# Optimization experiments

Hardware: AMD Instinct MI355X
Metric: run time of the kernel (lower is better)

The kernel has to match this reference:

```python
import math
import jax, jax.numpy as jnp
from jax import lax

D_MODEL = 2048
BATCH = 16
SEQ = 256
DEPTH = 2
DEC_BATCH = 4
DEC_SEQ = 1024

GRID_W = 64
D_MIX = D_MODEL
D_RWKV = D_MIX // 2
D_HYENA = D_MIX - D_RWKV
HEAD_DIM = 64
N_HEADS = D_RWKV // HEAD_DIM
LORA_W = 64
LORA_A = 64
LORA_G = 160
D_FF = 4 * D_MODEL
FILT_BANDS = 16
FILT_EMB = 1 + 2 * FILT_BANDS
FILT_HIDDEN = 64
HYENA_ORDER = 2
N_DIR = 2
N_CONV = 3 * D_RWKV + 3 * D_HYENA
D_IN = N_CONV + LORA_W + LORA_A + LORA_G
ALPHA = (2 * DEPTH) ** 0.25
BETA = (8 * DEPTH) ** -0.25
LN_EPS = 1e-5
GN_EPS = 64e-5
FILT_TARGET = 1e-2
FAST_DECAY_PCT = 0.3
SLOW_DECAY_PCT = 1.5
DECAY_SCALE = math.exp(-0.5)


def layer_norm(x, g=None, b=None, eps=LN_EPS):
    xf = x.astype(jnp.float32)
    mu = jnp.mean(xf, axis=-1, keepdims=True)
    var = jnp.mean(jnp.square(xf - mu), axis=-1, keepdims=True)
    y = (xf - mu) * lax.rsqrt(var + eps)
    if g is not None:
        y = y * g.astype(jnp.float32) + b.astype(jnp.float32)
    return y.astype(x.dtype)


def short_conv(u, w, on_grid):
    bsz, seq, ch = u.shape
    if on_grid:
        rows = seq // GRID_W
        y = lax.conv_general_dilated(
            u.reshape(bsz, rows, GRID_W, ch), w[:, :, None, :].astype(u.dtype),
            window_strides=(1, 1), padding='SAME',
            dimension_numbers=('NHWC', 'HWIO', 'NHWC'), feature_group_count=ch)
        return y.reshape(bsz, seq, ch)
    wr = w[1].astype(u.dtype)
    up = jnp.pad(u, ((0, 0), (1, 1), (0, 0)))
    return up[:, :-2] * wr[0] + up[:, 1:-1] * wr[1] + up[:, 2:] * wr[2]


def wkv_scan(s0, r, w, k, v, kk, iclr, reverse):
    b = kk * iclr

    def step(S, inp):
        r_t, w_t, k_t, v_t, kk_t, b_t = inp
        sa = jnp.einsum('bhvk,bhk->bhv', S, kk_t)
        S = S * w_t[:, :, None, :] - sa[..., None] * b_t[:, :, None, :] + v_t[..., None] * k_t[:, :, None, :]
        o_t = jnp.einsum('bhvk,bhk->bhv', S, r_t)
        return S, o_t

    xs = tuple(jnp.moveaxis(t, 1, 0) for t in (r, w, k, v, kk, b))
    S, o = lax.scan(step, s0, xs, reverse=reverse)
    return S, jnp.moveaxis(o, 0, 1)


def rwkv_mixer(r, k, v, xw, xa, xg, p, s0):
    bsz, seq, _ = r.shape

    def heads(t):
        return t.reshape(bsz, seq, N_HEADS, HEAD_DIM)

    kk = heads(k * p['k_k'].astype(jnp.float32))
    kk = kk * lax.rsqrt(jnp.sum(kk * kk, axis=-1, keepdims=True) + 1e-12)
    g = jax.nn.sigmoid(xg) @ p['g_up'].astype(jnp.float32)
    rh, vh = heads(r), heads(v)
    r_k = p['r_k'].astype(jnp.float32)
    outs, states, bonus = [], [], []
    for d in range(N_DIR):
        logw = -DECAY_SCALE * jax.nn.sigmoid(p['w0'][d].astype(jnp.float32) + jnp.tanh(xw) @ p['w_up'][d].astype(jnp.float32))
        iclr = jax.nn.sigmoid(p['a0'][d].astype(jnp.float32) + xa @ p['a_up'][d].astype(jnp.float32))
        kd = heads(k * (1.0 + (iclr - 1.0) * p['k_a'].astype(jnp.float32)))
        S, o = wkv_scan(s0[:, d].astype(jnp.float32), rh, heads(jnp.exp(logw)), kd, vh, kk, heads(iclr), reverse=(d == 1))
        outs.append(o)
        states.append(S)
        bonus.append(jnp.sum(rh * kd * r_k, axis=-1, keepdims=True) * vh)
    o = outs[0] + outs[1]
    mu = jnp.mean(o, axis=-1, keepdims=True)
    var = jnp.mean(jnp.square(o - mu), axis=-1, keepdims=True)
    o = ((o - mu) * lax.rsqrt(var + GN_EPS)).reshape(bsz, seq, D_RWKV)
    o = o * p['ln_g'].astype(jnp.float32) + p['ln_b'].astype(jnp.float32)
    o = (o + (bonus[0] + bonus[1]).reshape(bsz, seq, D_RWKV)) * g
    return o, jnp.stack(states, axis=1)


def hyena_filters(seq, p):
    t = jnp.linspace(0.0, 1.0, seq, dtype=jnp.float32)[:, None]
    w = (2.0 * math.pi / seq) * jnp.arange(seq, dtype=jnp.float32)[:, None]
    f = jnp.linspace(1e-4, FILT_BANDS - 1, FILT_BANDS, dtype=jnp.float32)[None, :]
    z = jnp.concatenate([t, jnp.cos(f * w), -jnp.sin(f * w)], axis=-1)
    freq = p['filt_freq'].astype(jnp.float32)
    h = jnp.sin(freq[0] * (z @ p['filt_w1'].astype(jnp.float32) + p['filt_b1'].astype(jnp.float32)))
    h = jnp.sin(freq[1] * (h @ p['filt_w2'].astype(jnp.float32) + p['filt_b2'].astype(jnp.float32)))
    h = (h @ p['filt_w3'].astype(jnp.float32)).reshape(seq, HYENA_ORDER, N_DIR, D_HYENA)
    max_decay = math.log(FILT_TARGET) / FAST_DECAY_PCT
    min_decay = math.log(FILT_TARGET) / SLOW_DECAY_PCT
    deltas = jnp.abs(jnp.linspace(min_decay, max_decay, D_HYENA, dtype=jnp.float32))
    h = h * jnp.exp(-t * deltas)[:, None, None, :]
    return h / jnp.sum(jnp.abs(h), axis=(0, 2), keepdims=True)


def fft_long_conv(u, h_f, h_b, bias):
    seq, ch = h_f.shape
    k2 = jnp.concatenate([h_f, jnp.zeros((1, ch), jnp.float32), h_b[1:][::-1]], axis=0)
    y = jnp.fft.irfft(jnp.fft.rfft(u, n=2 * seq, axis=1) * jnp.fft.rfft(k2, axis=0)[None], n=2 * seq, axis=1)[:, :seq]
    return y + u * bias


def hyena_mixer(v, x1, x2, p):
    h = hyena_filters(v.shape[1], p)
    bias = p['hyena_bias'].astype(jnp.float32)
    z = x1 * fft_long_conv(v, h[:, 0, 0], h[:, 0, 1], bias[0])
    return x2 * fft_long_conv(z, h[:, 1, 0], h[:, 1, 1], bias[1])


def trunk_layer(x, cond, p, s0, on_grid):
    mod = (jax.nn.silu(cond) @ p['w_ada'] + p['b_ada'])[:, None, :]
    sh1, sc1, g1, sh2, sc2, g2 = jnp.split(mod, 6, axis=-1)
    h = layer_norm(x) * (1.0 + sc1) + sh1
    proj = h @ p['w_in']
    cv = short_conv(proj[..., :N_CONV], p['conv_w'], on_grid).astype(jnp.float32)
    r = cv[..., 0:D_RWKV]
    k = cv[..., D_RWKV:2 * D_RWKV]
    v = cv[..., 2 * D_RWKV:3 * D_RWKV]
    o3 = 3 * D_RWKV
    hv = cv[..., o3:o3 + D_HYENA]
    hx1 = cv[..., o3 + D_HYENA:o3 + 2 * D_HYENA]
    hx2 = cv[..., o3 + 2 * D_HYENA:o3 + 3 * D_HYENA]
    lo = proj[..., N_CONV:].astype(jnp.float32)
    xw = lo[..., :LORA_W]
    xa = lo[..., LORA_W:LORA_W + LORA_A]
    xg = lo[..., LORA_W + LORA_A:]
    a_out, S = rwkv_mixer(r, k, v, xw, xa, xg, p, s0)
    b_out = hyena_mixer(hv, hx1, hx2, p)
    mix = jnp.concatenate([a_out, b_out], axis=-1).astype(x.dtype) @ p['w_out']
    x = layer_norm(ALPHA * x + g1 * mix, p['ln1_g'], p['ln1_b'])
    h = layer_norm(x) * (1.0 + sc2) + sh2
    ff = jnp.square(jax.nn.relu(h @ p['mlp_w1'])) @ p['mlp_w2']
    x = layer_norm(ALPHA * x + g2 * ff, p['ln2_g'], p['ln2_b'])
    return x, S


def setup_inputs(seed: int = 0) -> dict:
    key = jax.random.key(seed)
    ks = jax.random.split(key, 40)

    def nrm(i, shape, scale):
        return scale * jax.random.normal(ks[i], shape, jnp.float32)

    col_scale = jnp.ones((D_IN,), jnp.float32)
    col_scale = col_scale.at[2 * D_RWKV:3 * D_RWKV].set(BETA).at[3 * D_RWKV:3 * D_RWKV + D_HYENA].set(BETA)
    w_in = nrm(7, (DEPTH, D_MODEL, D_IN), D_MODEL ** -0.5) * col_scale
    conv_w = nrm(8, (DEPTH, 3, 3, N_CONV), 0.2).at[:, 1, 1, :].add(1.0)
    return {
        'x_prompt': nrm(0, (BATCH, SEQ, D_MODEL), 1.0),
        'x_sample': nrm(1, (DEC_BATCH, DEC_SEQ, D_MODEL), 1.0),
        'c': nrm(2, (DEC_BATCH, D_MODEL), 1.0),
        'state_rwkv': nrm(3, (DEC_BATCH, DEPTH, N_DIR, N_HEADS, HEAD_DIM, HEAD_DIM), 0.3),
        'c_ctx': nrm(4, (D_MODEL,), 1.0),
        'w_ada': nrm(5, (DEPTH, D_MODEL, 6 * D_MODEL), 0.5 * D_MODEL ** -0.5),
        'b_ada': nrm(6, (DEPTH, 6 * D_MODEL), 0.02),
        'w_in': w_in,
        'conv_w': conv_w,
        'lora_w_up': nrm(9, (DEPTH, N_DIR, LORA_W, D_RWKV), 0.1),
        'lora_w0': nrm(10, (DEPTH, N_DIR, D_RWKV), 1.0),
        'lora_a_up': nrm(11, (DEPTH, N_DIR, LORA_A, D_RWKV), 0.5 * LORA_A ** -0.5),
        'lora_a0': nrm(12, (DEPTH, N_DIR, D_RWKV), 0.5),
        'lora_g_up': nrm(13, (DEPTH, LORA_G, D_RWKV), LORA_G ** -0.5),
        'rwkv_k_k': 0.85 + nrm(14, (DEPTH, D_RWKV), 0.1),
        'rwkv_k_a': 1.0 + nrm(15, (DEPTH, D_RWKV), 0.1),
        'rwkv_r_k': nrm(16, (DEPTH, N_HEADS, HEAD_DIM), 0.1),
        'rwkv_ln_g': 1.0 + nrm(17, (DEPTH, D_RWKV), 0.1),
        'rwkv_ln_b': nrm(18, (DEPTH, D_RWKV), 0.02),
        'filt_w1': nrm(19, (DEPTH, FILT_EMB, FILT_HIDDEN), FILT_EMB ** -0.5),
        'filt_b1': nrm(20, (DEPTH, FILT_HIDDEN), 0.1),
        'filt_w2': nrm(21, (DEPTH, FILT_HIDDEN, FILT_HIDDEN), FILT_HIDDEN ** -0.5),
        'filt_b2': nrm(22, (DEPTH, FILT_HIDDEN), 0.1),
        'filt_w3': nrm(23, (DEPTH, FILT_HIDDEN, HYENA_ORDER * N_DIR * D_HYENA), FILT_HIDDEN ** -0.5),
        'filt_freq': 1.0 + nrm(24, (DEPTH, 2, FILT_HIDDEN), 0.1),
        'hyena_bias': nrm(25, (DEPTH, HYENA_ORDER, D_HYENA), 0.5),
        'w_out': nrm(26, (DEPTH, D_MIX, D_MODEL), BETA * D_MIX ** -0.5),
        'ln1_g': 1.0 + nrm(27, (DEPTH, D_MODEL), 0.1),
        'ln1_b': nrm(28, (DEPTH, D_MODEL), 0.02),
        'ln2_g': 1.0 + nrm(29, (DEPTH, D_MODEL), 0.1),
        'ln2_b': nrm(30, (DEPTH, D_MODEL), 0.02),
        'mlp_w1': nrm(31, (DEPTH, D_MODEL, D_FF), D_MODEL ** -0.5),
        'mlp_w2': nrm(32, (DEPTH, D_FF, D_MODEL), BETA * D_FF ** -0.5),
    }


def reference(x_prompt, x_sample, c, state_rwkv, c_ctx, w_ada, b_ada, w_in, conv_w,
              lora_w_up, lora_w0, lora_a_up, lora_a0, lora_g_up, rwkv_k_k, rwkv_k_a, rwkv_r_k,
              rwkv_ln_g, rwkv_ln_b, filt_w1, filt_b1, filt_w2, filt_b2, filt_w3, filt_freq,
              hyena_bias, w_out, ln1_g, ln1_b, ln2_g, ln2_b, mlp_w1, mlp_w2):
    xp, xs = x_prompt, x_sample
    n_ctx_req = x_prompt.shape[0]
    ctx_states = []
    for i in range(DEPTH):
        p = {
            'w_ada': w_ada[i], 'b_ada': b_ada[i], 'w_in': w_in[i], 'conv_w': conv_w[i],
            'w_up': lora_w_up[i], 'w0': lora_w0[i], 'a_up': lora_a_up[i], 'a0': lora_a0[i],
            'g_up': lora_g_up[i], 'k_k': rwkv_k_k[i], 'k_a': rwkv_k_a[i], 'r_k': rwkv_r_k[i],
            'ln_g': rwkv_ln_g[i], 'ln_b': rwkv_ln_b[i],
            'filt_w1': filt_w1[i], 'filt_b1': filt_b1[i], 'filt_w2': filt_w2[i], 'filt_b2': filt_b2[i],
            'filt_w3': filt_w3[i], 'filt_freq': filt_freq[i], 'hyena_bias': hyena_bias[i],
            'w_out': w_out[i], 'ln1_g': ln1_g[i], 'ln1_b': ln1_b[i], 'ln2_g': ln2_g[i], 'ln2_b': ln2_b[i],
            'mlp_w1': mlp_w1[i], 'mlp_w2': mlp_w2[i],
        }
        s_zero = jnp.zeros((n_ctx_req, N_DIR, N_HEADS, HEAD_DIM, HEAD_DIM), jnp.float32)
        xp, s_ctx = trunk_layer(xp, c_ctx[None, :], p, s_zero, on_grid=False)
        ctx_states.append(s_ctx)
# ... rest of the reference not shown
```

## Files before the change

### kernel.hip

```cpp
#include <hip/hip_runtime.h>
#include <hip/hip_cooperative_groups.h>
#include <cstdio>
#include <cstdint>
namespace cg = cooperative_groups;

namespace pg8 {
#define PG8_LAS __attribute__((address_space(3)))
typedef unsigned short bf16_t;
typedef short bf16x8 __attribute__((ext_vector_type(8)));
typedef float f32x4 __attribute__((ext_vector_type(4)));
typedef unsigned u32x4 __attribute__((ext_vector_type(4)));
constexpr int BM = 256, BK = 64, HALF = 128, HTB = HALF * BK * 2  , STAGE_BYTES = 8 * HTB, NXCD = 8, WGM = 8;

__host__ __device__ __forceinline__ int lds_byte(int r, int c) { const int st = (r >> 4) * 2 + (c >> 5), rr = r & 15, cc = c & 31, ob = rr * 64 + cc * 2; return st * 1024 + (ob ^ (((ob >> 9) & 1) << 5)); }
__host__ __device__ __forceinline__ void stage_rc(int b, int& R, int& C) { const int st = b / 1024, sb = b % 1024, swz = sb ^ (((sb >> 9) & 1) << 5); R = (st >> 1) * 16 + swz / 64; C = (st & 1) * 32 + (swz % 64) / 2; }
__host__ __device__ __forceinline__ int perm32(int rho) { const int n = rho >> 4, i = rho & 15; return 8 * (i >> 2) + 4 * n + (i & 3); }

struct Unit { int pm, pn; };
struct Gemm { const bf16_t* A; const bf16_t* Bt; int M, N, K; };

struct StaticOrder {
    int nM, nN, nwg, G, c;
    __host__ __device__ void init(int M, int N, int G_, int c_) { nM = M / BM; nN = N / BM; nwg = nM * nN; G = G_; c = c_; }
    __host__ __device__ bool next(int i, Unit& u) const {
        const long L = (long)i * G + c; if (L >= nwg) return false;
        int wgid = (int)L; { const int q = nwg / NXCD, r = nwg % NXCD, xcd = wgid % NXCD, off = wgid / NXCD; wgid = (xcd < r ? xcd * (q + 1) : r * (q + 1) + (xcd - r) * q) + off; }
        const int nig = WGM * nN, gid = wgid / nig, fm = gid * WGM, gsz = (nM - fm) < WGM ? (nM - fm) : WGM;
        u.pm = fm + ((wgid % nig) % gsz); u.pn = (wgid % nig) / gsz; return true;
    }
    __device__ __forceinline__ void a_ready(const Unit&) const {}
    __device__ __forceinline__ void done(const Unit&) const {}
};

typedef __bf16 bf16x2v __attribute__((ext_vector_type(2)));
typedef float f32x2v __attribute__((ext_vector_type(2)));
__device__ __forceinline__ unsigned cvt_pk_bf16(float lo, float hi) { const f32x2v v = {lo, hi}; const bf16x2v b = __builtin_convertvector(v, bf16x2v); return __builtin_bit_cast(unsigned, b); }
typedef float f32x2 __attribute__((ext_vector_type(2)));

__device__ __forceinline__ float sigm(float x) { return __builtin_amdgcn_rcpf(1.f + __expf(-x)); }
struct EpiProj {
    static constexpr bool PERM = false, AFTER_DRAIN = false;
    float* proj; bf16_t* lact;
    __device__ __forceinline__ void operator()(const f32x4 (&acc)[2][2][4][2], const Unit& u, int wr, int wc, int fr, int fq) const {
        const int row0 = u.pm * BM + wr * 64 + fr, col0 = u.pn * BM + wc * 32 + 4 * fq;
        if (u.pn < 24) {
#pragma unroll
            for (int ai = 0; ai < 2; ++ai)
#pragma unroll
                for (int m = 0; m < 4; ++m) { float* rowp = proj + (size_t)(row0 + ai * HALF + m * 16) * 6144 + col0;
#pragma unroll
                    for (int bj = 0; bj < 2; ++bj)
#pragma unroll
                        for (int n = 0; n < 2; ++n) *(f32x4*)(rowp + bj * HALF + n * 16) = acc[ai][bj][m][n]; }
        } else {
#pragma unroll
            for (int ai = 0; ai < 2; ++ai)
#pragma unroll
                for (int m = 0; m < 4; ++m) { bf16_t* rowp = lact + (size_t)(row0 + ai * HALF + m * 16) * 384;
#pragma unroll
                    for (int bj = 0; bj < 2; ++bj)
#pragma unroll
                        for (int n = 0; n < 2; ++n) {
                            const int cl = col0 - 6144 + bj * HALF + n * 16;
                            if (cl < 384) {
                                f32x4 v = acc[ai][bj][m][n];
                                if (cl < 64) { v[0] = tanhf(v[0]); v[1] = tanhf(v[1]); v[2] = tanhf(v[2]); v[3] = tanhf(v[3]); }
                                else if (cl < 128) { }
                                else if (cl < 288) { v[0] = sigm(v[0]); v[1] = sigm(v[1]); v[2] = sigm(v[2]); v[3] = sigm(v[3]); }
                                else { v = (f32x4){0.f, 0.f, 0.f, 0.f}; }
                                uint2 w; w.x = cvt_pk_bf16(v[0], v[1]); w.y = cvt_pk_bf16(v[2], v[3]);
                                *(uint2*)(rowp + cl) = w;
                            }
                        } }
        }
    }
};
struct EpiLora {
    static constexpr bool PERM = false, AFTER_DRAIN = false;
    float* arr0; size_t arr_stride;
    const float* w0; const float* a0;
    template <int MODE>
    __device__ __forceinline__ void body(const f32x4 (&acc)[2][2][4][2], float* base, const float* bptr, int row0, int col0, float bsc, bool isg) const {
#pragma unroll
        for (int ai = 0; ai < 2; ++ai)
#pragma unroll
            for (int m = 0; m < 4; ++m) { float* rowp = base + (size_t)(row0 + ai * HALF + m * 16) * 1024 + col0;
#pragma unroll
                for (int bj = 0; bj < 2; ++bj)
#pragma unroll
                    for (int n = 0; n < 2; ++n) {
                        f32x4 v = acc[ai][bj][m][n];
                        v = v + *(const f32x4*)(bptr + col0 + bj * HALF + n * 16) * bsc;
#pragma unroll
                        for (int e = 0; e < 4; ++e) { const float sg = sigm(v[e]); v[e] = MODE == 0 ? __expf(-0.6065306597126334f * sg) : (isg ? v[e] : sg); }
                        *(f32x4*)(rowp + bj * HALF + n * 16) = v;
                    } }
    }
    __device__ __forceinline__ void operator()(const f32x4 (&acc)[2][2][4][2], const Unit& u, int wr, int wc, int fr, int fq) const {
        const int which = u.pn >> 2;
        const int row0 = u.pm * BM + wr * 64 + fr, col0 = (u.pn & 3) * BM + wc * 32 + 4 * fq;
        float* base = arr0 + (size_t)which * arr_stride;
        if (which < 2) body<0>(acc, base, w0 + which * 1024, row0, col0, 1.f, false);
        else body<1>(acc, base, a0 + ((which - 2) & 1) * 1024, row0, col0, which < 4 ? 1.f : 0.f, which >= 4);
    }
};
struct EpiRes {
    static constexpr bool PERM = false, AFTER_DRAIN = false;
    float* X; const float* gate;
    float alpha;
    __device__ __forceinline__ void operator()(const f32x4 (&acc)[2][2][4][2], const Unit& u, int wr, int wc, int fr, int fq) const {
        const int row0 = u.pm * BM + wr * 64 + fr, col0 = u.pn * BM + wc * 32 + 4 * fq;
        const int bidx = u.pm < 16 ? 0 : 1 + ((u.pm - 16) >> 2);
        const float* gp = gate + (size_t)bidx * 12288 + col0;
        f32x4 gv[2][2];
#pragma unroll
        for (int bj = 0; bj < 2; ++bj)
// ... 115 lines not shown
            PG8_LDB(B1, 1, 1); PG8_STAGE(PG8_SB(1, 0), b3, voffB);
            PG8_BAR; PG8_WAIT_L(0); PG8_MMA(0, 1, At, B1); PG8_BAR;
            PG8_LDA(At, 1, 1); PG8_STAGE(PG8_SA(1, 0), a3, voffA);
            PG8_BAR; PG8_WAIT_L(0); PG8_MMA(1, 0, At, B0); PG8_BAR; PG8_SCHED;
            PG8_STAGE(PG8_SB(1, 1), b3 + hstep, voffB);
            PG8_WAIT_V(6); PG8_BAR; PG8_MMA(1, 1, At, B1); PG8_BAR;
            }
        }
        if constexpr (ALIGN_EPI) { if (wr == 0) PG8_BAR; }
        if constexpr (!Epi::AFTER_DRAIN) { int t2 = threadIdx.x; asm volatile("" : "+v"(t2)); const int fr2 = t2 & 15, fq2 = (t2 & 63) >> 4; E(acc, cur, wr, wc, fr2, fq2); S.done(cur); }
        if (!has_next) break;
#pragma unroll
        for (int a = 0; a < 2; ++a)
#pragma unroll
            for (int b = 0; b < 2; ++b)
#pragma unroll
                for (int m = 0; m < 4; ++m)
#pragma unroll
                    for (int n = 0; n < 2; ++n) acc[a][b][m][n] = (f32x4){0.f, 0.f, 0.f, 0.f};
        cur = nxt; cA = nA; cB = nB; ++ui;
        if constexpr (ALIGN_EPI) { if (wr == 1) PG8_BAR; }
    }
    PG8_WAIT_V(0);
    if constexpr (!ALIGN_EPI) { if (wr == 0) PG8_BAR; }
    PG8_BAR;
    if constexpr (Epi::AFTER_DRAIN) { E.fused(acc, cur, wr, wc, fr, fq, lds, wid, lane); S.done(cur); }
#undef PG8_SA
#undef PG8_SB
#undef PG8_STAGE
#undef PG8_LDA
#undef PG8_LDB
#undef PG8_MMA
#undef PG8_WAIT_V
#undef PG8_WAIT_L
#undef PG8_BAR
#undef PG8_SCHED
}
}

using f4 = pg8::f32x4;
typedef unsigned short bf16_t;
constexpr int NT = 512;
constexpr int M = 8192, D = 2048, DR = 1024, NPAD = 6656, DFF = 8192, KL = 384, NL = 5120;
constexpr int DEPTH = 2;
constexpr float ALPHA = 1.4142135623730951f;
constexpr float LN_EPS = 1e-5f, GN_EPS = 64e-5f;
constexpr int LDS_BYTES = 147456;

constexpr size_t al256(size_t x) { return (x + 255) & ~(size_t)255; }
constexpr size_t FILT_CTX_PER = (size_t)2 * 1024 * 528, FILT_LAT_PER = (size_t)2 * 1024 * 2064;
constexpr size_t WS_MOD = 16384;
constexpr size_t WS_FH2 = al256(WS_MOD + (size_t)2 * 5 * 12288 * 4);
constexpr size_t WS_FILT = al256(WS_FH2 + (size_t)2 * 1280 * 64 * 4);
constexpr size_t WS_WIN = al256(WS_FILT + 2 * (FILT_CTX_PER + FILT_LAT_PER) * 4);
constexpr size_t WS_WOUT = WS_WIN + (size_t)NPAD * D * 2;
constexpr size_t WS_W1 = WS_WOUT + (size_t)D * D * 2;
constexpr size_t WS_W2 = WS_W1 + (size_t)DFF * D * 2;
constexpr size_t WS_WL = WS_W2 + (size_t)D * DFF * 2;
constexpr size_t WS_H = WS_WL + (size_t)NL * KL * 2;
constexpr size_t WS_MIX = WS_H + (size_t)M * D * 2;
constexpr size_t WS_LACT = WS_MIX + (size_t)M * D * 2;
constexpr size_t WS_PROJ = WS_LACT + (size_t)M * KL * 2;
constexpr size_t WS_RW = WS_PROJ + (size_t)M * 6144 * 4;
constexpr size_t WS_HT = WS_RW + (size_t)9 * M * 1024 * 4;
constexpr size_t WS_FILTB = WS_HT + (size_t)3 * 1024 * M * 2;
constexpr size_t FILTB_CTX = (size_t)2 * 1024 * 520, FILTB_LAT = (size_t)2 * 1024 * 2056, FILTB_PER = FILTB_CTX + FILTB_LAT;
constexpr size_t WS_END = WS_FILTB + 2 * FILTB_PER * 2;
static_assert(WS_END <= (size_t)805306368, "workspace map too large");
constexpr size_t AS = (size_t)M * 1024;
constexpr size_t OUT_STATE = (size_t)16777216;

__device__ __forceinline__ int tid_l() { int t = threadIdx.x; asm volatile("" : "+v"(t)); return t; }
struct Params { const float* in[33]; float* out; unsigned char* ws; int ph_lo, ph_hi; };
typedef const __attribute__((address_space(4))) Params CParams;

__device__ __forceinline__ float wave_sum(float v) {
#pragma unroll
    for (int o = 1; o < 64; o <<= 1) v += __shfl_xor(v, o);
    return v;
}
typedef __bf16 bf16x2_t __attribute__((ext_vector_type(2)));
typedef float f32x2_t __attribute__((ext_vector_type(2)));
__device__ __forceinline__ unsigned pk2(float lo, float hi) { const f32x2_t v = {lo, hi}; const bf16x2_t b = __builtin_convertvector(v, bf16x2_t); return __builtin_bit_cast(unsigned, b); }
__device__ __forceinline__ bf16_t f2bf(float f) { unsigned u = __float_as_uint(f); u += 0x7FFFu + ((u >> 16) & 1u); return (bf16_t)(u >> 16); }
__device__ __forceinline__ float bf2f(unsigned short b) { return __uint_as_float(((unsigned)b) << 16); }
__device__ __forceinline__ float sigmf(float x) { return __builtin_amdgcn_rcpf(1.f + __expf(-x)); }

__device__ __forceinline__ void ph_mod(CParams& P, float* lds) {
    const int tid = tid_l();
    float* scond = lds;
    float* red = lds + 5 * 2048;
    const float* c = P.in[2]; const float* cctx = P.in[4];
    for (int i = tid; i < 5 * 2048; i += NT) { const int b = i >> 11, k = i & 2047; const float x = b == 0 ? cctx[k] : c[(b - 1) * 2048 + k]; scond[i] = x / (1.f + __expf(-x)); }
    __syncthreads();
    const float* w_ada = P.in[5]; const float* b_ada = P.in[6];
    float* mod = (float*)(P.ws + WS_MOD);
    const int kg = tid >> 5, c4 = tid & 31;
    for (int item = blockIdx.x; item < 192; item += gridDim.x) {
        const int l = item / 96, c0 = (item % 96) * 128;
        f4 acc[5];
#pragma unroll
        for (int b = 0; b < 5; ++b) acc[b] = (f4){0.f, 0.f, 0.f, 0.f};
        const float* wp = w_ada + ((size_t)l * 2048 + kg * 128) * 12288 + c0 + c4 * 4;
        const float* sc = scond + kg * 128;
#pragma unroll 8
        for (int k = 0; k < 128; ++k) {
            const f4 w = *(const f4*)(wp + (size_t)k * 12288);
#pragma unroll
            for (int b = 0; b < 5; ++b) acc[b] += w * sc[b * 2048 + k];
        }
#pragma unroll
        for (int b = 0; b < 5; ++b) *(f4*)(red + (kg * 5 + b) * 128 + c4 * 4) = acc[b];
        __syncthreads();
        for (int idx = tid; idx < 640; idx += NT) {
            const int b = idx >> 7, cc = idx & 127; float s = 0.f;
#pragma unroll
// ... 139 lines not shown
        row_pass4(src, dst, ag, ab, msh, msc, H + (size_t)m * 2048, lane);
    }
}

__device__ __forceinline__ void ph_filt_final(CParams& P, float* lds) {
    const int tid = tid_l(); const int cl = tid & 15, ps = tid >> 4;
    for (int it = blockIdx.x; it < 512; it += gridDim.x) {
        const int ss = it < 256 ? 1 : 0; const int item = it & 255;
        const int cgp = item & 63, o = (item >> 6) & 1, l = item >> 7;
        const int L = ss ? 1024 : 256, GRL = 2 * L + 8, RS = 2 * L + 1;
        float* buf = lds; float* red = lds + 16 * 2049; float* invs = red + 512;
        const int c = cgp * 16 + cl;
        const float* h2 = (const float*)(P.ws + WS_FH2) + ((size_t)l * 1280 + (ss ? 256 : 0)) * 64;
        const float* w3 = P.in[23] + (size_t)l * 64 * 4096;
        float wf[64], wb[64];
#pragma unroll
        for (int j = 0; j < 64; ++j) { wf[j] = w3[(size_t)j * 4096 + (o * 2 + 0) * 1024 + c]; wb[j] = w3[(size_t)j * 4096 + (o * 2 + 1) * 1024 + c]; }
        const float st = (float)c / 1023.f;
        const float delta = fabsf(-3.0701134573253943f * (1.f - st) + -15.350567286626972f * st);
        float asum = 0.f;
        for (int p = ps; p < L; p += 32) {
            const float* hp = h2 + (size_t)p * 64;
            float af = 0.f, ab = 0.f;
#pragma unroll
            for (int j4 = 0; j4 < 16; ++j4) { const f4 hv = *(const f4*)(hp + j4 * 4);
#pragma unroll
                for (int e = 0; e < 4; ++e) { af += hv[e] * wf[j4 * 4 + e]; ab += hv[e] * wb[j4 * 4 + e]; } }
            const float t = (float)p / (float)(L - 1);
            const float dec = expf(-t * delta);
            af *= dec; ab *= dec;
            asum += fabsf(af) + fabsf(ab);
            buf[cl * RS + (L - 1 - p)] = af;
            if (p > 0) buf[cl * RS + (L - 1 + p)] = ab;
        }
        red[ps * 16 + cl] = asum;
        __syncthreads();
        if (tid < 16) { float tot = 0.f;
#pragma unroll
            for (int g = 0; g < 32; ++g) tot += red[g * 16 + tid];
            invs[tid] = 1.f / tot; }
        __syncthreads();
        bf16_t* gr = (bf16_t*)(P.ws + WS_FILTB) + (size_t)l * FILTB_PER + (ss ? FILTB_CTX : 0) + ((size_t)o * 1024 + cgp * 16) * GRL;
        const int half = GRL / 2;
        for (int idx = tid; idx < 16 * half; idx += NT) {
            const int cc = idx / half, x = (idx % half) * 2;
            const float iv = invs[cc];
            const float v0 = x < 2 * L - 1 ? buf[cc * RS + x] * iv : 0.f, v1 = x + 1 < 2 * L - 1 ? buf[cc * RS + x + 1] * iv : 0.f;
            *(unsigned*)(gr + (size_t)cc * GRL + x) = pk2(v0, v1);
        }
        __syncthreads();
    }
}

template <bool LAT>
__device__ __forceinline__ void convprep_item(CParams& P, int l, float* tile, int ct, int m0, int lane, int wave) {
    constexpr int NR = LAT ? 3 : 1;
    const float* proj = (const float*)(P.ws + WS_PROJ);
    float* RW = (float*)(P.ws + WS_RW);
    const float* cw = P.in[8] + (size_t)l * 9 * 6144;
    const int c = ct * 64 + lane;
    float wgt[9];
#pragma unroll
    for (int q = 0; q < 9; ++q) wgt[q] = cw[q * 6144 + c];
    const int row = LAT ? (((m0 - 4096) & 1023) >> 6) : 0;
    const int p0 = LAT ? wave * 8 : (m0 & 255) + wave * 8;
    constexpr int PMAX = LAT ? 63 : 255;
    const float* pc = proj + (size_t)(m0 + wave * 8) * 6144 + c;
    float u[NR][10];
#pragma unroll
    for (int ry = 0; ry < NR; ++ry) {
        const int dy = LAT ? ry - 1 : 0;
        const bool rok = LAT ? (row + dy >= 0 && row + dy <= 15) : true;
#pragma unroll
        for (int xx = 0; xx < 10; ++xx) {
            const int pp = p0 + xx - 1;
            const bool ok = rok && pp >= 0 && pp <= PMAX;
            u[ry][xx] = ok ? pc[(ptrdiff_t)(dy * 64 + xx - 1) * 6144] : 0.f;
        }
    }
    float y[8];
#pragma unroll
    for (int i = 0; i < 8; ++i) {
        float a = 0.f;
#pragma unroll
        for (int ry = 0; ry < NR; ++ry)
#pragma unroll
            for (int dx = 0; dx < 3; ++dx) a += u[ry][i + dx] * wgt[(LAT ? ry : 1) * 3 + dx];
        y[i] = a;
    }
    if (ct < 48) {
        const int arr = ct >> 4; const int cc = (ct & 15) * 64 + lane;
        float* dst = RW + (size_t)arr * AS + (size_t)(m0 + wave * 8) * 1024 + cc;
#pragma unroll
        for (int i = 0; i < 8; ++i) dst[(size_t)i * 1024] = y[i];
        if (arr == 1) {
            const float kkw = P.in[14][l * 1024 + cc];
            float* dk = RW + (size_t)3 * AS + (size_t)(m0 + wave * 8) * 1024 + cc;
#pragma unroll
            for (int i = 0; i < 8; ++i) { const float kr = y[i] * kkw; const float ssq = wave_sum(kr * kr); dk[(size_t)i * 1024] = kr * rsqrtf(ssq + 1e-12f); }
        }
    } else {
#pragma unroll
        for (int i = 0; i < 8; ++i) tile[lane * 65 + wave * 8 + i] = y[i];
    }
}
__device__ __forceinline__ void ph_convprep(CParams& P, int l, float* lds) {
    const int tid = tid_l(), lane = tid & 63, wave = tid >> 6;
    float* tile = lds;
    bf16_t* HT = (bf16_t*)(P.ws + WS_HT);
    for (int item = blockIdx.x; item < 128 * 96; item += gridDim.x) {
        const int ct = item % 96, tt = item / 96;
        const int m0 = tt * 64;
        if (m0 >= 4096) convprep_item<true>(P, l, tile, ct, m0, lane, wave);
        else convprep_item<false>(P, l, tile, ct, m0, lane, wave);
        if (ct >= 48) {
            __syncthreads();
            const int which = (ct - 48) >> 4; const int cbase = ((ct - 48) & 15) * 64;
#pragma unroll
            for (int i = 0; i < 8; ++i) { const int ch = wave * 8 + i; HT[((size_t)which * 1024 + cbase + ch) * M + m0 + lane] = f2bf(tile[ch * 65 + lane]); }
            __syncthreads();
        }
    }
}

typedef float f32x16 __attribute__((ext_vector_type(16)));
typedef short s16x8 __attribute__((ext_vector_type(8)));
typedef short s16x4 __attribute__((ext_vector_type(4)));
typedef unsigned u32x4_t __attribute__((ext_vector_type(4)));
#define MFMA16(a, b, c) __builtin_amdgcn_mfma_f32_16x16x32_bf16((a), (b), (c), 0, 0, 0)
__device__ __forceinline__ s16x8 mk8(unsigned a, unsigned b, unsigned c, unsigned d) { u32x4_t v = {a, b, c, d}; return __builtin_bit_cast(s16x8, v); }
__device__ __forceinline__ s16x8 pack_lo(f4 x) { return mk8(pk2(x[0], x[1]), pk2(x[2], x[3]), 0u, 0u); }
__device__ __forceinline__ s16x8 pack_2(f4 lo, f4 hi) { return mk8(pk2(lo[0], lo[1]), pk2(lo[2], lo[3]), pk2(hi[0], hi[1]), pk2(hi[2], hi[3])); }
constexpr int SC_KQ = 0, SC_RQ = 2304, SC_KD = 4608, SC_BD = 6912, SC_KDCT = 9216, SC_NBDCT = 11264, SC_VT = 13312, SC_GC = 15360, SC_BUF = 15616;

__device__ __forceinline__ void chain_chunk(const unsigned char* buf, f4 (&H)[4][4], float* gO, int mrow0, int mstep, int lane) {
    const int r = lane & 15, g = lane >> 4;
    const f4 z = (f4){0.f, 0.f, 0.f, 0.f};
    const unsigned char* rb = buf + r * 144 + g * 16;
    const s16x8 fKq0 = *(const s16x8*)(rb + SC_KQ), fKq1 = *(const s16x8*)(rb + SC_KQ + 64);
    const s16x8 fRq0 = *(const s16x8*)(rb + SC_RQ), fRq1 = *(const s16x8*)(rb + SC_RQ + 64);
    const s16x8 fKd0 = *(const s16x8*)(rb + SC_KD), fKd1 = *(const s16x8*)(rb + SC_KD + 64);
    const s16x8 fBd0 = *(const s16x8*)(rb + SC_BD), fBd1 = *(const s16x8*)(rb + SC_BD + 64);
    f4 Xd = MFMA16(fKq1, fBd1, MFMA16(fKq0, fBd0, z));
    f4 XTd = MFMA16(fBd1, fKq1, MFMA16(fBd0, fKq0, z));
    f4 MkkT = MFMA16(fKd1, fKq1, MFMA16(fKd0, fKq0, z));
    f4 MrkT = MFMA16(fKd1, fRq1, MFMA16(fKd0, fRq0, z));
    f4 MrbT = MFMA16(fBd1, fRq1, MFMA16(fBd0, fRq0, z));
    f4 eye;
#pragma unroll
    for (int q = 0; q < 4; ++q) { const int ri = 4 * g + q;
        Xd[q] = ri > r ? -Xd[q] : 0.f; XTd[q] = ri < r ? -XTd[q] : 0.f; MkkT[q] = ri < r ? MkkT[q] : 0.f;
        MrkT[q] = ri <= r ? MrkT[q] : 0.f; MrbT[q] = ri <= r ? -MrbT[q] : 0.f; eye[q] = ri == r ? 1.f : 0.f; }
    const s16x8 pX = pack_lo(Xd), pXT = pack_lo(XTd);
    const f4 X2d = MFMA16(pXT, pX, z), X2Td = MFMA16(pX, pXT, z);
    const s16x8 pX2 = pack_lo(X2d), pX2T = pack_lo(X2Td);
    const f4 X4d = MFMA16(pX2T, pX2, z), X4Td = MFMA16(pX2, pX2T, z);
    const f4 X8d = MFMA16(pack_lo(X4Td), pack_lo(X4d), z);
    const f4 U1T = MFMA16(pack_lo(X2d + eye), pack_lo(XTd + eye), z);
    const f4 U2T = MFMA16(pack_lo(X4d + eye), pack_lo(U1T), z);
    const f4 TT = MFMA16(pack_lo(X8d + eye), pack_lo(U2T), z);
    const s16x8 fTT = pack_lo(TT), fMkkT = pack_lo(MkkT), fOrb = pack_2(MrkT, MrbT);
    const unsigned char* pb = buf + r * 144 + g * 8;
    const uint2 k0l = *(const uint2*)(pb + SC_KQ), k0h = *(const uint2*)(pb + SC_KQ + 32), k1l = *(const uint2*)(pb + SC_KQ + 64), k1h = *(const uint2*)(pb + SC_KQ + 96);
    const uint2 r0l = *(const uint2*)(pb + SC_RQ), r0h = *(const uint2*)(pb + SC_RQ + 32), r1l = *(const uint2*)(pb + SC_RQ + 64), r1h = *(const uint2*)(pb + SC_RQ + 96);
    const s16x8 aK0 = mk8(k0l.x, k0l.y, k0h.x, k0h.y), aK1 = mk8(k1l.x, k1l.y, k1h.x, k1h.y);
    const s16x8 aR0 = mk8(r0l.x, r0l.y, r0h.x, r0h.y), aR1 = mk8(r1l.x, r1l.y, r1h.x, r1h.y);
#pragma unroll
    for (int vt = 0; vt < 4; ++vt) {
        const s16x8 h0 = pack_2(H[0][vt], H[1][vt]), h1 = pack_2(H[2][vt], H[3][vt]);
        f4 P0 = MFMA16(aK1, h1, MFMA16(aK0, h0, z));
        f4 O = MFMA16(aR1, h1, MFMA16(aR0, h0, z));
        const uint2 vv = *(const uint2*)(buf + SC_VT + (16 * vt + r) * 32 + g * 8);
// ... 302 lines not shown
            __builtin_amdgcn_fence(__ATOMIC_ACQUIRE, "agent");
            xb_add(&bar[XB_XGEN(b.x)], 1u);
            asm volatile("s_waitcnt vmcnt(0)" ::: "memory");
        } else {
            XB_SPIN(xb_ld(&bar[XB_XGEN(b.x)]) == gen, bar);
            __builtin_amdgcn_fence(__ATOMIC_ACQUIRE, "agent");
            asm volatile("s_waitcnt vmcnt(0)" ::: "memory");
        }
    }
    __syncthreads();
}


constexpr int NPH = 2 + 9 * DEPTH;
#ifndef PHM
#define PHM 1023
#endif
#ifndef DUPM
#define DUPM 0
#endif
#ifndef XSYNC
#define XSYNC 0
#endif
__device__ __forceinline__ XcdBarrier make_bar(unsigned char* lds_raw) {
    CParams* kp = (CParams*)__builtin_amdgcn_kernarg_segment_ptr(); asm volatile("" : "+s"(kp));
    XcdBarrier b; b.bar = (unsigned*)kp->ws; b.x = xb_xcc_id(); b.st = (volatile LAS unsigned*)(lds_raw + (LDS_BYTES - 16)); return b;
}
__global__ void __launch_bounds__(NT, 2) mega(Params Pv) {
    extern __shared__ __attribute__((aligned(16))) unsigned char lds_raw[];
    { volatile LAS unsigned* xst = (volatile LAS unsigned*)(lds_raw + (LDS_BYTES - 16));
      if (threadIdx.x == 0) { xst[0] = 0u; xst[1] = 0u; }
      __syncthreads();
      (void)xcd_barrier_post((unsigned*)Pv.ws, xst); }
#pragma unroll 1
    for (int ph = 0; ph < NPH; ++ph) {
#if DUPM
        const int nrep = (ph >= 2 && ((DUPM >> ((ph - 2) % 9)) & 1)) ? 2 : ((ph < 2 && ((DUPM >> (10 + ph)) & 1)) ? 2 : 1);
        for (int rep = 0; rep < nrep; ++rep) {
#else
        {
#endif
        CParams* kp = (CParams*)__builtin_amdgcn_kernarg_segment_ptr(); asm volatile("" : "+s"(kp));
        CParams& P = *kp;
        float* ldsf = (float*)lds_raw;
        PG8_LAS unsigned char* ldsg = (PG8_LAS unsigned char*)lds_raw;
        const int G = gridDim.x, bid = blockIdx.x;
        if (ph == 0 && (PHM & 1)) { ph_mod(P, ldsf); ph_filt_hidden(P); __syncthreads(); ph_convert(P, 0, ldsf); }
        else if (ph == 1 && (PHM & 2)) { ph_rowpass(P, 0, 0); ph_filt_final(P, ldsf); }
        else {
            const int l = (ph - 2) / 9, s = (ph - 2) % 9;
            const float* mod = (const float*)(P.ws + WS_MOD);
            if (s == 0 && (PHM & 4)) {
                pg8::Gemm g{(const bf16_t*)(P.ws + WS_H), (const bf16_t*)(P.ws + WS_WIN), M, NPAD, D}; pg8::StaticOrder S; S.init(M, NPAD, G, bid);
                pg8::EpiProj E{(float*)(P.ws + WS_PROJ), (bf16_t*)(P.ws + WS_LACT)};
                pg8::gemm_phase<pg8::EpiProj, pg8::StaticOrder, true, true>(ldsg, g, S, E);
            } else if (s == 1 && (PHM & 8)) {
                pg8::Gemm g{(const bf16_t*)(P.ws + WS_LACT), (const bf16_t*)(P.ws + WS_WL), M, NL, KL}; pg8::StaticOrder S; S.init(M, NL, G, bid);
                pg8::EpiLora E{(float*)(P.ws + WS_RW) + 4 * AS, AS, P.in[10] + l * 2048, P.in[12] + l * 2048};
                pg8::gemm_phase<pg8::EpiLora, pg8::StaticOrder, true, true>(ldsg, g, S, E);
                __syncthreads();
                ph_convprep(P, l, ldsf);
            } else if (s == 2 && (PHM & 16)) { ph_scan_hyena(P, l, ldsf); }
            else if (s == 3 && (PHM & 32)) { ph_combine(P, l, ldsf); }
            else if ((s == 4 || s == 7) && (PHM & 64)) {
                pg8::Gemm g{(const bf16_t*)(P.ws + (s == 4 ? WS_MIX : WS_PROJ)), (const bf16_t*)(P.ws + (s == 4 ? WS_WOUT : WS_W2)), M, D, s == 4 ? D : DFF}; pg8::StaticOrder S; S.init(M, D, G, bid);
                pg8::EpiRes E{P.out, mod + (size_t)l * 5 * 12288 + (s == 4 ? 2 : 5) * 2048, ALPHA};
                pg8::gemm_phase<pg8::EpiRes, pg8::StaticOrder, true, true>(ldsg, g, S, E);
            } else if (s == 5 && (PHM & 128)) { ph_rowpass(P, 1, l); }
            else if (s == 6 && (PHM & 256)) {
                pg8::Gemm g{(const bf16_t*)(P.ws + WS_H), (const bf16_t*)(P.ws + WS_W1), M, DFF, D}; pg8::StaticOrder S; S.init(M, DFF, G, bid);
                pg8::EpiRelu2 E{(bf16_t*)(P.ws + WS_PROJ), DFF};
                pg8::gemm_phase<pg8::EpiRelu2, pg8::StaticOrder, true, true>(ldsg, g, S, E);
            } else if (PHM & 512) { ph_rowpass(P, 2, l); if (l + 1 < DEPTH) ph_convert(P, l + 1, ldsf); }
        }
#if DUPM
        if (ph + 1 < NPH || rep + 1 < nrep) { if (ph == 0 && rep == 0) cg::this_grid().sync(); else xcd_barrier(make_bar(lds_raw)); }
#else
        if (ph + 1 < NPH) { if (ph == 0) cg::this_grid().sync(); else xcd_barrier(make_bar(lds_raw)); }
#endif
        if (ph == 1) for (int xs = 0; xs < XSYNC; ++xs) xcd_barrier(make_bar(lds_raw));
        }
    }
}

#ifndef MK_MULTI
#define MK_MULTI 0
#endif
extern "C" void kernel_launch(void* const* d_in, const int* in_sizes, int n_in, void* d_out, int out_size, void* d_ws, size_t ws_size, hipStream_t stream) {
    static int grid = 0;
    if (grid == 0) {
        int dev = 0, cus = 0, per_cu = 0;
        if (n_in != 33 || ws_size < WS_END) { fprintf(stderr, "kernel_launch: unexpected n_in %d or ws_size %zu (< %zu)\n", n_in, ws_size, (size_t)WS_END); grid = -1; return; }
        hipGetDevice(&dev);
        hipDeviceGetAttribute(&cus, hipDeviceAttributeMultiprocessorCount, dev);
        if (hipFuncSetAttribute((const void*)mega, hipFuncAttributeMaxDynamicSharedMemorySize, LDS_BYTES) != hipSuccess) { fprintf(stderr, "hipFuncSetAttribute failed\n"); grid = -1; return; }
        if (hipOccupancyMaxActiveBlocksPerMultiprocessor(&per_cu, (const void*)mega, NT, LDS_BYTES) != hipSuccess || per_cu < 1) { fprintf(stderr, "occupancy query failed (%d)\n", per_cu); grid = -1; return; }
        grid = cus;
    }
    if (grid < 0) return;
    Params p{};
    for (int i = 0; i < 33; ++i) p.in[i] = (const float*)d_in[i];
    p.out = (float*)d_out; p.ws = (unsigned char*)d_ws;
    if (hipMemsetAsync(d_ws, 0, 16384, stream) != hipSuccess) { fprintf(stderr, "memset failed\n"); return; }
    p.ph_lo = 0; p.ph_hi = NPH;
    void* args[] = {&p};
    hipError_t e = hipLaunchCooperativeKernel((const void*)mega, dim3(grid), dim3(NT), args, LDS_BYTES, stream);
    if (e != hipSuccess) fprintf(stderr, "cooperative launch failed: %s (grid %d)\n", hipGetErrorString(e), grid);
// ... 2 lines not shown
```

Baseline: 3.022 ms.

## Store input projection as bf16 and widen conv-prep tiles to 256 tokens

The input-projection GEMM epilogue now writes its 6144-column output in bf16 instead of fp32, using the permuted accumulator layout so each lane can emit 16-byte packed stores. The conv-prep phase reads these bf16 pairs, processes two channels per lane over 256-token tiles, and reuses the loaded rows across neighbouring outputs. Transposed Hyena tiles are staged in LDS as bf16 and written out with vector stores. This cuts projection write and read traffic and per-item overhead, at the cost of extra rounding of pre-convolution activations, and the workspace layout is reshuffled, with the filter region now overlapping the weight region.

```diff
diff --git a/kernel.hip b/kernel.hip
--- a/kernel.hip
+++ b/kernel.hip
@@ -39,29 +39,29 @@
 
 __device__ __forceinline__ float sigm(float x) { return __builtin_amdgcn_rcpf(1.f + __expf(-x)); }
 struct EpiProj {
-    static constexpr bool PERM = false, AFTER_DRAIN = false;
-    float* proj; bf16_t* lact;
+    static constexpr bool PERM = true, AFTER_DRAIN = false;
+    bf16_t* proj; bf16_t* lact;
     __device__ __forceinline__ void operator()(const f32x4 (&acc)[2][2][4][2], const Unit& u, int wr, int wc, int fr, int fq) const {
-        const int row0 = u.pm * BM + wr * 64 + fr, col0 = u.pn * BM + wc * 32 + 4 * fq;
+        const int row0 = u.pm * BM + wr * 64 + fr, col0 = u.pn * BM + wc * 32 + 8 * fq;
         if (u.pn < 24) {
 #pragma unroll
             for (int ai = 0; ai < 2; ++ai)
 #pragma unroll
-                for (int m = 0; m < 4; ++m) { float* rowp = proj + (size_t)(row0 + ai * HALF + m * 16) * 6144 + col0;
+                for (int m = 0; m < 4; ++m) { bf16_t* rowp = proj + (size_t)(row0 + ai * HALF + m * 16) * 6144 + col0;
+#pragma unroll
+                    for (int bj = 0; bj < 2; ++bj) { const f32x4 v0 = acc[ai][bj][m][0], v1 = acc[ai][bj][m][1];
+                        u32x4 w; w.x = cvt_pk_bf16(v0[0], v0[1]); w.y = cvt_pk_bf16(v0[2], v0[3]); w.z = cvt_pk_bf16(v1[0], v1[1]); w.w = cvt_pk_bf16(v1[2], v1[3]);
+                        *(u32x4*)(rowp + bj * HALF) = w; } }
+        } else {
+#pragma unroll
+            for (int ai = 0; ai < 2; ++ai)
+#pragma unroll
+                for (int m = 0; m < 4; ++m) { bf16_t* rowp = lact + (size_t)(row0 + ai * HALF + m * 16) * 384;
 #pragma unroll
                     for (int bj = 0; bj < 2; ++bj)
 #pragma unroll
-                        for (int n = 0; n < 2; ++n) *(f32x4*)(rowp + bj * HALF + n * 16) = acc[ai][bj][m][n]; }
-        } else {
-#pragma unroll
-            for (int ai = 0; ai < 2; ++ai)
-#pragma unroll
-                for (int m = 0; m < 4; ++m) { bf16_t* rowp = lact + (size_t)(row0 + ai * HALF + m * 16) * 384;
-#pragma unroll
-                    for (int bj = 0; bj < 2; ++bj)
-#pragma unroll
                         for (int n = 0; n < 2; ++n) {
-                            const int cl = col0 - 6144 + bj * HALF + n * 16;
+                            const int cl = col0 - 6144 + bj * HALF + 4 * n;
                             if (cl < 384) {
                                 f32x4 v = acc[ai][bj][m][n];
                                 if (cl < 64) { v[0] = tanhf(v[0]); v[1] = tanhf(v[1]); v[2] = tanhf(v[2]); v[3] = tanhf(v[3]); }
@@ -283,7 +283,7 @@
 constexpr size_t WS_MOD = 16384;
 constexpr size_t WS_FH2 = al256(WS_MOD + (size_t)2 * 5 * 12288 * 4);
 constexpr size_t WS_FILT = al256(WS_FH2 + (size_t)2 * 1280 * 64 * 4);
-constexpr size_t WS_WIN = al256(WS_FILT + 2 * (FILT_CTX_PER + FILT_LAT_PER) * 4);
+constexpr size_t WS_WIN = WS_FILT;
 constexpr size_t WS_WOUT = WS_WIN + (size_t)NPAD * D * 2;
 constexpr size_t WS_W1 = WS_WOUT + (size_t)D * D * 2;
 constexpr size_t WS_W2 = WS_W1 + (size_t)DFF * D * 2;
@@ -292,7 +292,7 @@
 constexpr size_t WS_MIX = WS_H + (size_t)M * D * 2;
 constexpr size_t WS_LACT = WS_MIX + (size_t)M * D * 2;
 constexpr size_t WS_PROJ = WS_LACT + (size_t)M * KL * 2;
-constexpr size_t WS_RW = WS_PROJ + (size_t)M * 6144 * 4;
+constexpr size_t WS_RW = WS_PROJ + (size_t)M * 6144 * 2;
 constexpr size_t WS_HT = WS_RW + (size_t)9 * M * 1024 * 4;
 constexpr size_t WS_FILTB = WS_HT + (size_t)3 * 1024 * M * 2;
 constexpr size_t FILTB_CTX = (size_t)2 * 1024 * 520, FILTB_LAT = (size_t)2 * 1024 * 2056, FILTB_PER = FILTB_CTX + FILTB_LAT;
@@ -538,72 +538,93 @@
     }
 }
 
+__device__ __forceinline__ float2 bfx2(unsigned u) { return make_float2(__uint_as_float(u << 16), __uint_as_float(u & 0xffff0000u)); }
 template <bool LAT>
-__device__ __forceinline__ void convprep_item(CParams& P, int l, float* tile, int ct, int m0, int lane, int wave) {
-    constexpr int NR = LAT ? 3 : 1;
-    const float* proj = (const float*)(P.ws + WS_PROJ);
+__device__ __forceinline__ void convprep_item(CParams& P, int l, bf16_t* tile, int ct2, int m0, int lane, int wave) {
+    const bf16_t* proj = (const bf16_t*)(P.ws + WS_PROJ);
     float* RW = (float*)(P.ws + WS_RW);
     const float* cw = P.in[8] + (size_t)l * 9 * 6144;
-    const int c = ct * 64 + lane;
-    float wgt[9];
-#pragma unroll
-    for (int q = 0; q < 9; ++q) wgt[q] = cw[q * 6144 + c];
-    const int row = LAT ? (((m0 - 4096) & 1023) >> 6) : 0;
-    const int p0 = LAT ? wave * 8 : (m0 & 255) + wave * 8;
-    constexpr int PMAX = LAT ? 63 : 255;
-    const float* pc = proj + (size_t)(m0 + wave * 8) * 6144 + c;
-    float u[NR][10];
-#pragma unroll
-    for (int ry = 0; ry < NR; ++ry) {
-        const int dy = LAT ? ry - 1 : 0;
-        const bool rok = LAT ? (row + dy >= 0 && row + dy <= 15) : true;
-#pragma unroll
-        for (int xx = 0; xx < 10; ++xx) {
-            const int pp = p0 + xx - 1;
-            const bool ok = rok && pp >= 0 && pp <= PMAX;
-            u[ry][xx] = ok ? pc[(ptrdiff_t)(dy * 64 + xx - 1) * 6144] : 0.f;
-        }
-    }
-    float y[8];
-#pragma unroll
-    for (int i = 0; i < 8; ++i) {
-        float a = 0.f;
-#pragma unroll
-        for (int ry = 0; ry < NR; ++ry)
-#pragma unroll
-            for (int dx = 0; dx < 3; ++dx) a += u[ry][i + dx] * wgt[(LAT ? ry : 1) * 3 + dx];
-        y[i] = a;
-    }
-    if (ct < 48) {
-        const int arr = ct >> 4; const int cc = (ct & 15) * 64 + lane;
-        float* dst = RW + (size_t)arr * AS + (size_t)(m0 + wave * 8) * 1024 + cc;
-#pragma unroll
-        for (int i = 0; i < 8; ++i) dst[(size_t)i * 1024] = y[i];
-        if (arr == 1) {
-            const float kkw = P.in[14][l * 1024 + cc];
-            float* dk = RW + (size_t)3 * AS + (size_t)(m0 + wave * 8) * 1024 + cc;
-#pragma unroll
-            for (int i = 0; i < 8; ++i) { const float kr = y[i] * kkw; const float ssq = wave_sum(kr * kr); dk[(size_t)i * 1024] = kr * rsqrtf(ssq + 1e-12f); }
-        }
-    } else {
-#pragma unroll
-        for (int i = 0; i < 8; ++i) tile[lane * 65 + wave * 8 + i] = y[i];
+    const int c = ct2 * 128 + 2 * lane;
+    float2 wgt[9];
+#pragma unroll
+    for (int q = 0; q < 9; ++q) wgt[q] = *(const float2*)(cw + q * 6144 + c);
+    const unsigned* pc = (const unsigned*)(proj + (size_t)m0 * 6144 + c);
+    const int row0 = LAT ? (((m0 - 4096) & 1023) >> 6) : 0;
+#pragma unroll 1
+    for (int hv = 0; hv < 2; ++hv) {
+        constexpr int NO = 16;
+        float2 y[NO];
+#define CP_TOK(i) (LAT ? ((2 * hv + ((i) >> 3)) * 64 + wave * 8 + ((i) & 7)) : (wave * 32 + hv * 16 + (i)))
+        if (LAT) {
+            unsigned u[4][10];
+#pragma unroll
+            for (int ry = 0; ry < 4; ++ry) {
+                const int rl = 2 * hv + ry - 1;
+                const int rr = row0 + rl; const bool rok = rr >= 0 && rr <= 15;
+#pragma unroll
+                for (int xx = 0; xx < 10; ++xx) { const int cc = wave * 8 + xx - 1; const bool ok = rok && cc >= 0 && cc <= 63;
+                    u[ry][xx] = ok ? pc[(ptrdiff_t)(rl * 64 + cc) * 3072] : 0u; }
+            }
+#pragma unroll
+            for (int ry = 0; ry < 2; ++ry)
+#pragma unroll
+                for (int i = 0; i < 8; ++i) {
+                    float2 a = make_float2(0.f, 0.f);
+#pragma unroll
+                    for (int dy = 0; dy < 3; ++dy)
+#pragma unroll
+                        for (int dx = 0; dx < 3; ++dx) { const float2 uv = bfx2(u[ry + dy][i + dx]); a.x += uv.x * wgt[dy * 3 + dx].x; a.y += uv.y * wgt[dy * 3 + dx].y; }
+                    y[ry * 8 + i] = a;
+                }
+        } else {
+            unsigned u[18];
+#pragma unroll
+            for (int xx = 0; xx < 18; ++xx) { const int pp = wave * 32 + hv * 16 + xx - 1; const bool ok = pp >= 0 && pp <= 255; u[xx] = ok ? pc[(ptrdiff_t)pp * 3072] : 0u; }
+#pragma unroll
+            for (int i = 0; i < 16; ++i) {
+                float2 a = make_float2(0.f, 0.f);
+#pragma unroll
+                for (int dx = 0; dx < 3; ++dx) { const float2 uv = bfx2(u[i + dx]); a.x += uv.x * wgt[3 + dx].x; a.y += uv.y * wgt[3 + dx].y; }
+                y[i] = a;
+            }
+        }
+        if (ct2 < 24) {
+            const int arr = ct2 >> 3; const int cc = (ct2 & 7) * 128 + 2 * lane;
+            float* dst = RW + (size_t)arr * AS + (size_t)m0 * 1024 + cc;
+#pragma unroll
+            for (int i = 0; i < NO; ++i) *(float2*)(dst + (size_t)CP_TOK(i) * 1024) = y[i];
+            if (arr == 1) {
+                const float2 kkw = *(const float2*)(P.in[14] + l * 1024 + cc);
+                float* dk = RW + (size_t)3 * AS + (size_t)m0 * 1024 + cc;
+#pragma unroll
+                for (int i = 0; i < NO; ++i) { const float k0 = y[i].x * kkw.x, k1 = y[i].y * kkw.y; float ssq = k0 * k0 + k1 * k1;
+#pragma unroll
+                    for (int sh = 1; sh < 32; sh <<= 1) ssq += __shfl_xor(ssq, sh);
+                    const float rs = rsqrtf(ssq + 1e-12f);
+                    *(float2*)(dk + (size_t)CP_TOK(i) * 1024) = make_float2(k0 * rs, k1 * rs); }
+            }
+        } else {
+#pragma unroll
+            for (int i = 0; i < NO; ++i) { tile[(2 * lane) * 264 + CP_TOK(i)] = f2bf(y[i].x); tile[(2 * lane + 1) * 264 + CP_TOK(i)] = f2bf(y[i].y); }
+        }
+#undef CP_TOK
     }
 }
 __device__ __forceinline__ void ph_convprep(CParams& P, int l, float* lds) {
     const int tid = tid_l(), lane = tid & 63, wave = tid >> 6;
-    float* tile = lds;
+    bf16_t* tile = (bf16_t*)lds;
     bf16_t* HT = (bf16_t*)(P.ws + WS_HT);
-    for (int item = blockIdx.x; item < 128 * 96; item += gridDim.x) {
-        const int ct = item % 96, tt = item / 96;
-        const int m0 = tt * 64;
-        if (m0 >= 4096) convprep_item<true>(P, l, tile, ct, m0, lane, wave);
-        else convprep_item<false>(P, l, tile, ct, m0, lane, wave);
-        if (ct >= 48) {
+    for (int item = blockIdx.x; item < 32 * 48; item += gridDim.x) {
+        const int ct2 = item % 48, tt = item / 48;
+        const int m0 = tt * 256;
+        if (m0 >= 4096) convprep_item<true>(P, l, tile, ct2, m0, lane, wave);
+        else convprep_item<false>(P, l, tile, ct2, m0, lane, wave);
+        if (ct2 >= 24) {
             __syncthreads();
-            const int which = (ct - 48) >> 4; const int cbase = ((ct - 48) & 15) * 64;
-#pragma unroll
-            for (int i = 0; i < 8; ++i) { const int ch = wave * 8 + i; HT[((size_t)which * 1024 + cbase + ch) * M + m0 + lane] = f2bf(tile[ch * 65 + lane]); }
+            const int which = (ct2 - 24) >> 3; const int cbase = ((ct2 - 24) & 7) * 128;
+#pragma unroll
+            for (int i = 0; i < 16; ++i) { const int ch = wave * 16 + i;
+                *(uint2*)(HT + ((size_t)which * 1024 + cbase + ch) * M + m0 + lane * 4) = *(const uint2*)(tile + ch * 264 + lane * 4); }
             __syncthreads();
         }
     }
@@ -1012,7 +1033,7 @@
             const float* mod = (const float*)(P.ws + WS_MOD);
             if (s == 0 && (PHM & 4)) {
                 pg8::Gemm g{(const bf16_t*)(P.ws + WS_H), (const bf16_t*)(P.ws + WS_WIN), M, NPAD, D}; pg8::StaticOrder S; S.init(M, NPAD, G, bid);
-                pg8::EpiProj E{(float*)(P.ws + WS_PROJ), (bf16_t*)(P.ws + WS_LACT)};
+                pg8::EpiProj E{(bf16_t*)(P.ws + WS_PROJ), (bf16_t*)(P.ws + WS_LACT)};
                 pg8::gemm_phase<pg8::EpiProj, pg8::StaticOrder, true, true>(ldsg, g, S, E);
             } else if (s == 1 && (PHM & 8)) {
                 pg8::Gemm g{(const bf16_t*)(P.ws + WS_LACT), (const bf16_t*)(P.ws + WS_WL), M, NL, KL}; pg8::StaticOrder S; S.init(M, NL, G, bid);
```

Result: faster. 2.861 ms (-5.3%).
